# Performance work log

Measured on AMD Instinct MI355X. Metric: run time of the kernel, lower is better.

The kernel has to match this reference:

```python
import math
import numpy as np
import jax
import jax.numpy as jnp
from jax import lax

D_MODEL = 1024
BATCH = 2
SEQ = 8192
DEPTH = 2

CTX_LEN = 256
GRID_W = 64
N_EVEN = (DEPTH + 1) // 2
N_ODD = DEPTH // 2

SSD_HEADS = 16
SSD_HEAD_DIM = 64
SSD_WIDTH = SSD_HEADS * SSD_HEAD_DIM
SSD_GROUPS = 2
SSD_STATE = 128
SSD_CHUNK = 128
CONV_K = 5
CONV_CH = SSD_WIDTH + 2 * SSD_GROUPS * SSD_STATE

GLA_HEADS = 4
GLA_KEY_DIM = 128
GLA_VAL_DIM = 256
GLA_K = GLA_HEADS * GLA_KEY_DIM
GLA_V = GLA_HEADS * GLA_VAL_DIM
GLA_RANK = 16
GLA_GATE_NORMALIZER = 16.0
GLA_CHUNK = 64

E_SPLITS = (SSD_WIDTH, CONV_CH, 2 * SSD_HEADS, GLA_K, GLA_K, GLA_V, GLA_V, 2 * GLA_RANK)
E_IN = SSD_WIDTH + CONV_CH + 2 * SSD_HEADS + 2 * GLA_K + 2 * GLA_V + 2 * GLA_RANK
E_MIX = SSD_WIDTH + GLA_V

ATT_HEADS = 16
ATT_KV_HEADS = 4
ATT_GROUP = ATT_HEADS // ATT_KV_HEADS
ATT_HEAD_DIM = 128
ATT_W = ATT_HEADS * ATT_HEAD_DIM
ATT_KV_W = ATT_KV_HEADS * ATT_HEAD_DIM
WINDOW = 128
ATT_BLOCK = 128
ROPE_BASE = 10000.0
ROPE_FREQS = ATT_HEAD_DIM // 4
O_IN = 2 * ATT_KV_W + 2 * ATT_W
NORM_EPS = 1e-6


def rms_norm(t, g):
    tf = t.astype(jnp.float32)
    y = tf * lax.rsqrt(jnp.mean(tf * tf, axis=-1, keepdims=True) + NORM_EPS)
    return (y * g.astype(jnp.float32)).astype(t.dtype)


def split_cols(t, sizes):
    idx = np.cumsum(np.array(sizes))[:-1].tolist()
    return jnp.split(t, idx, axis=-1)


def _flip(t):
    return jnp.flip(t, axis=1)


def adaln(cvec, w, b):
    mod = (jnp.dot(jax.nn.silu(cvec), w) + b)[:, None, :]
    return jnp.split(mod, 3, axis=-1)


def centered_dwconv(t, w, b):
    half = (w.shape[0] - 1) // 2
    out = lax.conv_general_dilated(t, w.astype(t.dtype)[:, None, :], window_strides=(1,), padding=[(half, half)],
                                   dimension_numbers=('NWC', 'WIO', 'NWC'), feature_group_count=t.shape[-1])
    return out + b.astype(t.dtype)


def ssd_scan(xs, dt, a, bm, cm, init):
    bsz, seq, _, hd = xs.shape
    T = SSD_CHUNK
    nc = seq // T
    G, R, N = SSD_GROUPS, SSD_HEADS // SSD_GROUPS, SSD_STATE
    xdt = (xs * dt[..., None]).reshape(bsz, nc, T, G, R, hd)
    cs = jnp.cumsum((dt * a).reshape(bsz, nc, T, G, R), axis=2)
    bm = bm.reshape(bsz, nc, T, G, N)
    cm = cm.reshape(bsz, nc, T, G, N)
    incl = jnp.tril(jnp.ones((T, T), bool))[:, :, None, None]
    seg = jnp.exp(jnp.where(incl, cs[:, :, :, None] - cs[:, :, None, :], -jnp.inf))
    cb = jnp.einsum('bcign,bcjgn->bcijg', cm, bm)
    y_diag = jnp.einsum('bcijg,bcijgr,bcjgrp->bcigrp', cb, seg, xdt)
    u = jnp.einsum('bctgn,bctgr,bctgrp->bcgrpn', bm, jnp.exp(cs[:, :, -1:] - cs), xdt)
    chunk_decay = jnp.exp(cs[:, :, -1])

    def step(state, inp):
        d, uc = inp
        return d[..., None, None] * state + uc, state

    final, starts = lax.scan(step, init, (jnp.moveaxis(chunk_decay, 1, 0), jnp.moveaxis(u, 1, 0)))
    starts = jnp.moveaxis(starts, 0, 1)
    y_off = jnp.einsum('bcign,bcigr,bcgrpn->bcigrp', cm, jnp.exp(cs), starts)
    return (y_diag + y_off).reshape(bsz, seq, SSD_HEADS, hd), final


def ssd_mixer(z, xbc, dt_raw, conv_w, conv_b, dt_bias, a_log, d_skip, norm_g, init):
    bsz, seq, _ = z.shape
    xbc = jax.nn.silu(centered_dwconv(xbc, conv_w, conv_b))
    xs, bm, cm = split_cols(xbc, (SSD_WIDTH, SSD_GROUPS * SSD_STATE, SSD_GROUPS * SSD_STATE))
    xs = xs.reshape(bsz, seq, SSD_HEADS, SSD_HEAD_DIM)
    bm = bm.reshape(bsz, seq, SSD_GROUPS, SSD_STATE)
    cm = cm.reshape(bsz, seq, SSD_GROUPS, SSD_STATE)
    dt = jax.nn.softplus(dt_raw.reshape(bsz, seq, 2, SSD_HEADS) + dt_bias.astype(jnp.float32))
    a = -jnp.exp(a_log.astype(jnp.float32))
    y_f, fin_f = ssd_scan(xs, dt[:, :, 0], a[0], bm, cm, init[0])
    y_b, fin_b = ssd_scan(_flip(xs), _flip(dt[:, :, 1]), a[1], _flip(bm), _flip(cm), init[1])
    y = y_f + _flip(y_b) + d_skip.astype(jnp.float32)[:, None] * xs
    gsz = SSD_WIDTH // SSD_GROUPS
    y = y.reshape(bsz, seq, SSD_GROUPS, gsz) * jax.nn.silu(z).reshape(bsz, seq, SSD_GROUPS, gsz)
    y = rms_norm(y, norm_g.reshape(SSD_GROUPS, gsz))
    return y.reshape(bsz, seq, SSD_WIDTH), (fin_f, fin_b)


def gla_scan(q, k, v, lg, init):
    bsz, seq, nh, dk = q.shape
    dv = v.shape[-1]
    T = GLA_CHUNK
    nc = seq // T
    q = q.reshape(bsz, nc, T, nh, dk) * (dk ** -0.5)
    k = k.reshape(bsz, nc, T, nh, dk)
    v = v.reshape(bsz, nc, T, nh, dv)
    cs = jnp.cumsum(lg.reshape(bsz, nc, T, nh, dk), axis=2)
    q_dec = q * jnp.exp(cs)
    att = jnp.einsum('bcihd,bcjhd->bchij', q_dec, k * jnp.exp(-cs))
    att = jnp.where(jnp.tril(jnp.ones((T, T), bool)), att, 0.0)
    o_intra = jnp.einsum('bchij,bcjhe->bcihe', att, v)
    u = jnp.einsum('bcthd,bcthe->bchde', k * jnp.exp(cs[:, :, -1:] - cs), v)
    chunk_decay = jnp.exp(cs[:, :, -1])

    def step(state, inp):
        d, uc = inp
        return d[..., None] * state + uc, state

    final, starts = lax.scan(step, init, (jnp.moveaxis(chunk_decay, 1, 0), jnp.moveaxis(u, 1, 0)))
    starts = jnp.moveaxis(starts, 0, 1)
    o_inter = jnp.einsum('bcthd,bchde->bcthe', q_dec, starts)
    return (o_intra + o_inter).reshape(bsz, seq, nh, dv), final


def gla_mixer(q, k, v, g, g_lr, gate_w, gate_b, norm_g, init):
    bsz, seq, _ = q.shape
    lr = g_lr.reshape(bsz, seq, 2, GLA_RANK)
    logits = jnp.einsum('bldr,drk->bldk', lr, gate_w.astype(jnp.float32)) + gate_b.astype(jnp.float32)
    lg = (jax.nn.log_sigmoid(logits) / GLA_GATE_NORMALIZER).reshape(bsz, seq, 2, GLA_HEADS, GLA_KEY_DIM)
    qh = q.reshape(bsz, seq, GLA_HEADS, GLA_KEY_DIM)
    kh = k.reshape(bsz, seq, GLA_HEADS, GLA_KEY_DIM)
    vh = v.reshape(bsz, seq, GLA_HEADS, GLA_VAL_DIM)
    o_f, fin_f = gla_scan(qh, kh, vh, lg[:, :, 0], init[0])
    o_b, fin_b = gla_scan(_flip(qh), _flip(kh), _flip(vh), _flip(lg[:, :, 1]), init[1])
    o = rms_norm(o_f + _flip(o_b), norm_g.reshape(GLA_HEADS, GLA_VAL_DIM)).reshape(bsz, seq, GLA_V)
    return o * jax.nn.silu(g), (fin_f, fin_b)


def even_layer(x, xc, c, c_ctx, norm_g, mod_w, mod_b, w_in, conv_w, conv_b, dt_bias, a_log, d_skip,
               ssd_norm, gla_gate_w, gla_gate_b, gla_norm, w_out, update_ctx):
    f32 = jnp.float32

    def branch_inputs(stream, cvec):
        shift, scale, gate = adaln(cvec, mod_w, mod_b)
        h = rms_norm(stream, norm_g) * (1 + scale) + shift
        return [p.astype(f32) for p in split_cols(jnp.dot(h, w_in), E_SPLITS)], gate

    def mixers(parts, ssd_init, gla_init):
        z, xbc, dt_raw, q, k, v, g, g_lr = parts
        y_ssd, ssd_fin = ssd_mixer(z, xbc, dt_raw, conv_w, conv_b, dt_bias, a_log, d_skip, ssd_norm, ssd_init)
        y_gla, gla_fin = gla_mixer(q, k, v, g, g_lr, gla_gate_w, gla_gate_b, gla_norm, gla_init)
        return jnp.concatenate([y_ssd, y_gla], axis=-1), ssd_fin, gla_fin

    bsz = x.shape[0]
    ssd0 = jnp.zeros((bsz, SSD_GROUPS, SSD_HEADS // SSD_GROUPS, SSD_HEAD_DIM, SSD_STATE), f32)
    gla0 = jnp.zeros((bsz, GLA_HEADS, GLA_KEY_DIM, GLA_VAL_DIM), f32)
    ctx_parts, ctx_gate = branch_inputs(xc, c_ctx[None])
    y_c, ssd_fin, gla_fin = mixers(ctx_parts, (ssd0, ssd0), (gla0, gla0))
    lat_parts, lat_gate = branch_inputs(x, c)
    y, _, _ = mixers(lat_parts, ssd_fin, gla_fin)
    x = x + (lat_gate * jnp.dot(y, w_out)).astype(x.dtype)
    if update_ctx:
        xc = xc + (ctx_gate * jnp.dot(y_c, w_out)).astype(xc.dtype)
    return x, xc


def axial_rope_tables(seq):
    rows = seq // GRID_W
    row = jnp.repeat(jnp.arange(rows, dtype=jnp.float32), GRID_W)
    col = jnp.tile(jnp.arange(GRID_W, dtype=jnp.float32), rows)
    inv = 1.0 / (ROPE_BASE ** (jnp.arange(ROPE_FREQS, dtype=jnp.float32) / ROPE_FREQS))
    ang = jnp.stack([row[:, None] * inv, col[:, None] * inv], axis=1)
    return jnp.cos(ang), jnp.sin(ang)


def apply_axial_rope(t, cos, sin):
    bsz, seq, nh, dh = t.shape
    t = t.reshape(bsz, seq, nh, 2, 2, ROPE_FREQS)
    t1, t2 = t[..., 0, :], t[..., 1, :]
    cs = cos[None, :, None]
    sn = sin[None, :, None]
    return jnp.stack([t1 * cs - t2 * sn, t2 * cs + t1 * sn], axis=-2).reshape(bsz, seq, nh, dh)


def _heads(t, n):
    return t.reshape(t.shape[0], t.shape[1], n, ATT_HEAD_DIM)


def band_blocks(t, nb):
    tp = jnp.pad(t, ((0, 0), (ATT_BLOCK, ATT_BLOCK), (0, 0), (0, 0)))
    tp = tp.reshape(t.shape[0], nb + 2, ATT_BLOCK, t.shape[2], t.shape[3])
    return jnp.concatenate([tp[:, :-2], tp[:, 1:-1], tp[:, 2:]], axis=2)


def band_mask(nb, seq):
    qpos = jnp.arange(nb)[:, None] * ATT_BLOCK + jnp.arange(ATT_BLOCK)[None]
    kpos = (jnp.arange(nb)[:, None] - 1) * ATT_BLOCK + jnp.arange(3 * ATT_BLOCK)[None]
    inside = (kpos >= 0) & (kpos < seq)
    return (jnp.abs(qpos[:, :, None] - kpos[:, None, :]) <= WINDOW) & inside[:, None, :]


def attend_with_sink(qb, key_sets, sink):
    scores = []
    for k, _, mask in key_sets:
        spec = 'bnqhgd,bnkhd->bnhgqk' if k.ndim == 5 else 'bnqhgd,bkhd->bnhgqk'
        s = jnp.einsum(spec, qb, k)
        if mask is not None:
            s = jnp.where(mask[None, :, None, None], s, -jnp.inf)
        scores.append(s)
    sink_l = sink.reshape(ATT_KV_HEADS, ATT_GROUP)[None, None, :, :, None, None]
    m = sink_l
    for s in scores:
        m = jnp.maximum(m, jnp.max(s, axis=-1, keepdims=True))
    denom = jnp.exp(sink_l - m)[..., 0]
    out = 0.0
    for s, (_, v, _) in zip(scores, key_sets):
        p = jnp.exp(s - m)
        denom = denom + jnp.sum(p, axis=-1)
        spec = 'bnhgqk,bnkhd->bnqhgd' if v.ndim == 5 else 'bnhgqk,bkhd->bnqhgd'
        out = out + jnp.einsum(spec, p, v)
    return out / jnp.moveaxis(denom, -1, 2)[..., None]


def odd_layer(x, xc, c, c_ctx, norm_g, mod_w, mod_b, w_in, q_norm, k_norm, sink, w_out, update_ctx):
    f32 = jnp.float32
    bsz, seq, _ = x.shape
    n_ctx = xc.shape[1]
    scale = ATT_HEAD_DIM ** -0.5
# ... rest of the reference not shown
```

## Files before the change

### kernel.hip

```cpp
#include <hip/hip_runtime.h>
#include <hip/hip_cooperative_groups.h>
#include <stdint.h>
#include <math.h>
#include <cstdio>
namespace cg = cooperative_groups;
#ifndef PROBE_SKIP
#define PROBE_SKIP 0
#endif
#ifndef PROBE_MASK
#define PROBE_MASK 0u
#endif

typedef unsigned short bf16_t;
#define DEV __device__ __forceinline__

DEV float bf2f(bf16_t v) { return __uint_as_float(((unsigned)v) << 16); }
typedef float f32x2_t __attribute__((ext_vector_type(2))); typedef __bf16 bf16x2_t __attribute__((ext_vector_type(2)));
DEV unsigned pk2(float lo, float hi) { const f32x2_t v = {lo, hi}; const bf16x2_t b = __builtin_convertvector(v, bf16x2_t); return __builtin_bit_cast(unsigned, b); }
DEV bf16_t f2bf(float f) { return (bf16_t)(pk2(f, 0.f) & 0xffffu); }
DEV float fexp(float x) { return __builtin_amdgcn_exp2f(x * 1.4426950408889634f); }
DEV float siluf(float x) { return x / (1.f + fexp(-x)); }
DEV float silu_fast(float x) { return x * __builtin_amdgcn_rcpf(1.f + fexp(-x)); }
DEV float softplusf(float x) { return x > 20.f ? x : log1pf(fexp(x)); }
DEV float logsigmoidf(float x) { return fminf(x, 0.f) - log1pf(fexp(-fabsf(x))); }
// ... 44 lines not shown

__host__ __device__ __forceinline__ int lds_byte(int r, int c) { const int st = (r >> 4) * 2 + (c >> 5), rr = r & 15, cc = c & 31, ob = rr * 64 + cc * 2; return st * 1024 + (ob ^ (((ob >> 9) & 1) << 5)); }
__host__ __device__ __forceinline__ void stage_rc(int b, int& R, int& C) { const int st = b / 1024, sb = b % 1024, swz = sb ^ (((sb >> 9) & 1) << 5); R = (st >> 1) * 16 + swz / 64; C = (st & 1) * 32 + (swz % 64) / 2; }
__host__ __device__ __forceinline__ int perm32(int rho) { const int n = rho >> 4, i = rho & 15; return 8 * (i >> 2) + 4 * n + (i & 3); }

struct Unit { int pm, pn; };
struct Gemm { const bf16_t* A; const bf16_t* Bt; int M, N, K; };

struct StaticOrder {
    int nM, nN, nwg, G, c;
    __host__ __device__ void init(int M, int N, int G_, int c_) { nM = M / BM; nN = N / BM; nwg = nM * nN; G = G_; c = c_; }
    __host__ __device__ bool next(int i, Unit& u) const {
        const long L = (long)i * G + c; if (L >= nwg) return false;
        int wgid = (int)L; { const int q = nwg / NXCD, r = nwg % NXCD, xcd = wgid % NXCD, off = wgid / NXCD; wgid = (xcd < r ? xcd * (q + 1) : r * (q + 1) + (xcd - r) * q) + off; }
        const int nig = WGM * nN, gid = wgid / nig, fm = gid * WGM, gsz = (nM - fm) < WGM ? (nM - fm) : WGM;
        u.pm = fm + ((wgid % nig) % gsz); u.pn = (wgid % nig) / gsz; return true;
    }
    __device__ __forceinline__ void a_ready(const Unit&) const {}
    __device__ __forceinline__ void done(const Unit&) const {}
};
__device__ __forceinline__ unsigned cvt_pk_bf16(float lo, float hi) { unsigned r; asm volatile("v_cvt_pk_bf16_f32 %0, %1, %2" : "=v"(r) : "v"(lo), "v"(hi)); return r; }
__device__ __forceinline__ float silu_e(float x) { return x * __builtin_amdgcn_rcpf(1.f + fexp(-x)); }

__device__ __forceinline__ void store_unit_bf16(const f32x4 (&acc)[2][2][4][2], bf16_t* base, int ld, int colt, bool act, const Unit& u, int wr, int wc, int fr, int fq) {
    const int row0 = u.pm * BM + wr * 64 + fr; const int col0 = colt + wc * 32 + 8 * fq;
#pragma unroll
    for (int ai = 0; ai < 2; ++ai)
#pragma unroll
        for (int m = 0; m < 4; ++m) { bf16_t* rowp = base + (size_t)(row0 + ai * HALF + m * 16) * ld + col0;
#pragma unroll
            for (int bj = 0; bj < 2; ++bj) { f32x4 v0 = acc[ai][bj][m][0], v1 = acc[ai][bj][m][1];
                if (act) { v0 = (f32x4){silu_e(v0[0]), silu_e(v0[1]), silu_e(v0[2]), silu_e(v0[3])}; v1 = (f32x4){silu_e(v1[0]), silu_e(v1[1]), silu_e(v1[2]), silu_e(v1[3])}; }
                u32x4 w; w.x = cvt_pk_bf16(v0[0], v0[1]); w.y = cvt_pk_bf16(v0[2], v0[3]); w.z = cvt_pk_bf16(v1[0], v1[1]); w.w = cvt_pk_bf16(v1[2], v1[3]);
                *(u32x4*)(rowp + bj * HALF) = w; } }
}
struct EpiProj0 {
    static constexpr bool PERM = true, AFTER_DRAIN = false;
    bf16_t *Y0, *XBC, *Q0, *K0, *V0; float* DTLR;
    __device__ __forceinline__ void operator()(const f32x4 (&acc)[2][2][4][2], const Unit& u, int wr, int wc, int fr, int fq) const {
        const int pn = u.pn;
        if (pn == 22) {
            if (wc < 2) { const int row0 = u.pm * BM + wr * 64 + fr;
#pragma unroll
                for (int ai = 0; ai < 2; ++ai)
#pragma unroll
                    for (int m = 0; m < 4; ++m) { float* rp = DTLR + (size_t)(row0 + ai * HALF + m * 16) * 64 + wc * 32 + 8 * fq; *(f32x4*)rp = acc[ai][0][m][0]; *(f32x4*)(rp + 4) = acc[ai][0][m][1]; } }
            return;
        }
        bf16_t* base; int ld, colt; bool act = false;
        if (pn < 8) { base = Y0; ld = 2048; colt = pn * 256; act = true; }
        else if (pn < 14) { base = XBC; ld = 1536; colt = (pn - 8) * 256; }
        else if (pn < 16) { base = Q0; ld = 512; colt = (pn - 14) * 256; }
        else if (pn < 18) { base = K0; ld = 512; colt = (pn - 16) * 256; }
        else { base = V0; ld = 1024; colt = (pn - 18) * 256; }
        store_unit_bf16(acc, base, ld, colt, act, u, wr, wc, fr, fq);
    }
};
struct EpiProj1 {
    static constexpr bool PERM = true, AFTER_DRAIN = false;
    bf16_t *K1, *V1, *Q1, *G1; const float *qn, *kn, *rope; PG8_LAS float* part;
    __device__ __forceinline__ void operator()(const f32x4 (&acc)[2][2][4][2], const Unit& u, int wr, int wc, int fr, int fq) const {
        const int pn = u.pn; bf16_t* base; int ld, colt; bool act = false;
        if (pn < 2) { base = K1; ld = 512; colt = pn * 256; }
        else if (pn < 4) { base = V1; ld = 512; colt = (pn - 2) * 256; }
        else if (pn < 12) { base = Q1; ld = 2048; colt = (pn - 4) * 256; }
        else { base = G1; ld = 2048; colt = (pn - 12) * 256; act = true; }
        const bool isk = pn < 2, isq = pn >= 4 && pn < 12;
        if (!(isk || isq)) { store_unit_bf16(acc, base, ld, colt, act, u, wr, wc, fr, fq); return; }
#pragma unroll
        for (int ai = 0; ai < 2; ++ai)
#pragma unroll
            for (int m = 0; m < 4; ++m)
#pragma unroll
                for (int bj = 0; bj < 2; ++bj) { const f32x4 x0 = acc[ai][bj][m][0], x1 = acc[ai][bj][m][1];
                    float s = (x0[0] * x0[0] + x0[1] * x0[1]) + (x0[2] * x0[2] + x0[3] * x0[3]) + (x1[0] * x1[0] + x1[1] * x1[1]) + (x1[2] * x1[2] + x1[3] * x1[3]);
                    s += __shfl_xor(s, 16); s += __shfl_xor(s, 32);
                    if (fq == 0) part[(ai * HALF + wr * 64 + m * 16 + fr) * 8 + bj * 4 + wc] = s; }
        asm volatile("s_waitcnt lgkmcnt(0)" ::: "memory"); __builtin_amdgcn_s_barrier(); asm volatile("" ::: "memory");
        const int a = wc >> 1, f0 = 16 * (wc & 1) + 4 * fq;
        const float* gn = (isq ? qn : kn) + a * 64 + f0;
        const f32x4 g0 = *(const f32x4*)gn, g1 = *(const f32x4*)(gn + 32);
        const float osc = isq ? 0.08838834764831845f * 1.4426950408889634f : 1.f;
        const int col0 = colt + wc * 32 + 8 * fq;
#pragma unroll
        for (int ai = 0; ai < 2; ++ai)
#pragma unroll
            for (int m = 0; m < 4; ++m) { const int rowl = ai * HALF + wr * 64 + m * 16 + fr, row = u.pm * BM + rowl, t = row & 8191, pos = a ? (t & 63) : (t >> 6);
                const f32x4 cs = *(const f32x4*)(rope + pos * 32 + f0), sn = *(const f32x4*)(rope + 4096 + pos * 32 + f0);
                bf16_t* rowp = base + (size_t)row * ld + col0;
#pragma unroll
                for (int bj = 0; bj < 2; ++bj) { const f32x4 p4 = *(const PG8_LAS f32x4*)(part + rowl * 8 + bj * 4);
                    const float rstd = __builtin_amdgcn_rsqf(((p4[0] + p4[1]) + (p4[2] + p4[3])) * (1.f / 128.f) + 1e-6f) * osc;
                    const f32x4 t1 = acc[ai][bj][m][0] * g0 * rstd, t2 = acc[ai][bj][m][1] * g1 * rstd;
                    const f32x4 o1 = t1 * cs - t2 * sn, o2 = t2 * cs + t1 * sn;
                    u32x4 w; w.x = cvt_pk_bf16(o1[0], o1[1]); w.y = cvt_pk_bf16(o1[2], o1[3]); w.z = cvt_pk_bf16(o2[0], o2[1]); w.w = cvt_pk_bf16(o2[2], o2[3]);
                    *(u32x4*)(rowp + bj * HALF) = w; } }
    }
};
struct EpiResid {
    static constexpr bool PERM = false, AFTER_DRAIN = false;
    const float* res; float* out; const float* mod; bool do_store;
    __device__ __forceinline__ void operator()(const f32x4 (&acc)[2][2][4][2], const Unit& u, int wr, int wc, int fr, int fq) const {
        const int b = (u.pm * BM) / 8192; const float* gate = mod + b * 3072 + 2048;
        const int col0 = u.pn * BM + wc * 32 + 4 * fq;
        f32x4 gv[2][2];
#pragma unroll
        for (int bj = 0; bj < 2; ++bj)
#pragma unroll
            for (int n = 0; n < 2; ++n) gv[bj][n] = *(const f32x4*)(gate + col0 + bj * HALF + n * 16);
#pragma unroll
        for (int ai = 0; ai < 2; ++ai)
#pragma unroll
            for (int m = 0; m < 4; ++m) { const size_t off = (size_t)(u.pm * BM + ai * HALF + wr * 64 + m * 16 + fr) * 1024 + col0;
#pragma unroll
                for (int bj = 0; bj < 2; ++bj)
#pragma unroll
                    for (int n = 0; n < 2; ++n) { const f32x4 r = *(const f32x4*)(res + off + bj * HALF + n * 16); const f32x4 ov_ = r + gv[bj][n] * acc[ai][bj][m][n]; if (do_store) *(f32x4*)(out + off + bj * HALF + n * 16) = ov_; } }
    }
};
template <class Epi, class Sched, bool ALIGN_EPI = false, bool SP2 = false>
__device__ __forceinline__ void gemm_phase(PG8_LAS unsigned char* lds, const Gemm g, const Sched& S, const Epi& E) {
    const int tid = threadIdx.x, wid = __builtin_amdgcn_readfirstlane(tid >> 6), lane = tid & 63, wr = wid >> 2, wc = wid & 3, fr = lane & 15, fq = lane >> 4;
    const int K = g.K, nt = K / BK;
    unsigned voffA[2], voffB[2];
#pragma unroll
    for (int i = 0; i < 2; ++i) { int R, C; stage_rc(tid * 16 + i * 8192, R, C); const int Rb = Epi::PERM ? ((R & ~31) + perm32(R & 31)) : R;
        voffA[i] = (unsigned)(R * K + C) * 2u; voffB[i] = (unsigned)(Rb * K + C) * 2u; }
    const size_t kstep = (size_t)(BK * 2);
    const size_t hstep = (size_t)HALF * K * 2;
    const size_t tstep = 2 * hstep;
    const unsigned ldsw = (unsigned)wid * 1024u;
    const int aoff = lds_byte(wr * 64 + fr, fq * 8), boff = lds_byte(wc * 32 + fr, fq * 8);
#define PG8_SA(b, h) (((b) * 2 + (h)) * HTB)
#define PG8_SB(b, h) ((4 + (b) * 2 + (h)) * HTB)
#define PG8_STAGE(bufoff, gbase, voff) do { _Pragma("unroll") for (int _i = 0; _i < 2; ++_i) \
        __builtin_amdgcn_global_load_lds((const unsigned*)((const char*)(gbase) + (voff)[_i]), (PG8_LAS unsigned*)(lds + (bufoff) + ldsw + _i * 8192), 16, 0, 0); } while (0)
#define PG8_LDA(dst, b, h) do { _Pragma("unroll") for (int m = 0; m < 4; ++m) _Pragma("unroll") for (int k = 0; k < 2; ++k) dst[m][k] = *(const PG8_LAS bf16x8*)(lds + PG8_SA(b, h) + aoff + m * 2048 + k * 1024); } while (0)
#define PG8_LDB(dst, b, h) do { _Pragma("unroll") for (int n = 0; n < 2; ++n) _Pragma("unroll") for (int k = 0; k < 2; ++k) dst[n][k] = *(const PG8_LAS bf16x8*)(lds + PG8_SB(b, h) + boff + n * 2048 + k * 1024); } while (0)
#define PG8_MMA(ai, bj, At, Bt) do { __builtin_amdgcn_s_setprio(1); _Pragma("unroll") for (int m = 0; m < 4; ++m) _Pragma("unroll") for (int n = 0; n < 2; ++n) _Pragma("unroll") for (int k = 0; k < 2; ++k) \
        acc[ai][bj][m][n] = __builtin_amdgcn_mfma_f32_16x16x32_bf16(Bt[n][k], At[m][k], acc[ai][bj][m][n], 0, 0, 0); __builtin_amdgcn_s_setprio(0); } while (0)
#define PG8_WAIT_V(n) asm volatile("s_waitcnt vmcnt(" #n ")" ::: "memory")
#define PG8_WAIT_L(n) asm volatile("s_waitcnt lgkmcnt(" #n ")" ::: "memory")
#define PG8_BAR __builtin_amdgcn_s_barrier()
#define PG8_SCHED __builtin_amdgcn_sched_barrier(0)
    Unit cur, nxt; int ui = 0;
    if (!S.next(0, cur)) return;
    f32x4 acc[2][2][4][2];
#pragma unroll
    for (int a = 0; a < 2; ++a)
#pragma unroll
        for (int b = 0; b < 2; ++b)
#pragma unroll
            for (int m = 0; m < 4; ++m)
#pragma unroll
                for (int n = 0; n < 2; ++n) acc[a][b][m][n] = (f32x4){0.f, 0.f, 0.f, 0.f};
    bf16x8 At[4][2], B0[2][2], B1[2][2];
    const char* cA = (const char*)g.A + (size_t)cur.pm * tstep; const char* cB = (const char*)g.Bt + (size_t)cur.pn * tstep;
    S.a_ready(cur);
    if constexpr (SP2) {
        PG8_STAGE(PG8_SB(0, 0), cB, voffB); PG8_STAGE(PG8_SB(0, 1), cB + hstep, voffB); PG8_STAGE(PG8_SA(0, 0), cA, voffA); PG8_STAGE(PG8_SA(0, 1), cA + hstep, voffA);
        if (wr == 1) PG8_BAR;
        PG8_WAIT_V(2); PG8_BAR;
        PG8_STAGE(PG8_SB(1, 0), cB + kstep, voffB); PG8_STAGE(PG8_SA(1, 0), cA + kstep, voffA); PG8_STAGE(PG8_SB(1, 1), cB + hstep + kstep, voffB);
        PG8_WAIT_V(6); PG8_BAR;
    } else {
        PG8_STAGE(PG8_SB(0, 0), cB, voffB); PG8_STAGE(PG8_SA(0, 0), cA, voffA); PG8_STAGE(PG8_SB(0, 1), cB + hstep, voffB); PG8_STAGE(PG8_SA(0, 1), cA + hstep, voffA);
        if (wr == 1) PG8_BAR;
        PG8_WAIT_V(4); PG8_BAR;
        PG8_STAGE(PG8_SB(1, 0), cB + kstep, voffB); PG8_STAGE(PG8_SA(1, 0), cA + kstep, voffA); PG8_STAGE(PG8_SB(1, 1), cB + hstep + kstep, voffB);
        PG8_WAIT_V(6); PG8_BAR;
    }
    for (;;) {
        const bool has_next = S.next(ui + 1, nxt);
        const char* nA = has_next ? (const char*)g.A + (size_t)nxt.pm * tstep : cA; const char* nB = has_next ? (const char*)g.Bt + (size_t)nxt.pn * tstep : cB;
        for (int t = 0; t < nt; t += 2) {
            const bool last = (t == nt - 2);
            const char* a1 = cA + (size_t)(t + 1) * kstep;
            const char* a2 = last ? nA : cA + (size_t)(t + 2) * kstep; const char* b2 = last ? nB : cB + (size_t)(t + 2) * kstep;
            const char* a3 = a2 + kstep; const char* b3 = b2 + kstep;
// ... 95 lines not shown
    v4u o; o.x = pk2(s[0 * 33], s[1 * 33]); o.y = pk2(s[2 * 33], s[3 * 33]); o.z = pk2(s[4 * 33], s[5 * 33]); o.w = pk2(s[6 * 33], s[7 * 33]);
    const int drow = headbase >= 0 ? headbase + qk_pos((n0 & 127) + n) : drow0 + n;
    *(v4u*)(WT + (size_t)drow * K + k0 + 8 * c) = o; }
  LDS_WAIT(); asm volatile("" ::: "memory");
}
DEV void prologue_phase(const Params& p, LAS unsigned char* lds) {
  const int tid = threadIdx.x, lane = tid & 63, wave = tid >> 6;
  unsigned char* ws = p.ws;
  float* MOD = (float*)(ws + WS_MOD);
  {
    LAS float* sc = (LAS float*)lds;
    LAS float* part = (LAS float*)(lds + 12288);
    for (int i = tid; i < 3072; i += 512) { const int v = i >> 10, k = i & 1023; const float cv = v < 2 ? p.in[1][v * 1024 + k] : p.in[3][k]; sc[i] = siluf(cv); }
    __syncthreads();
    for (int task = blockIdx.x; task < 96; task += gridDim.x) {
      const int l = task / 48, n0 = (task % 48) * 64; const float* w = l ? p.in[19] : p.in[5]; const float* bb = l ? p.in[20] : p.in[6];
      const int col = tid & 63, ks = tid >> 6;
      float a0 = 0.f, a1 = 0.f, a2 = 0.f;
#pragma unroll 8
      for (int k = ks * 128; k < ks * 128 + 128; ++k) { const float wv = w[(size_t)k * 3072 + n0 + col]; a0 += sc[k] * wv; a1 += sc[1024 + k] * wv; a2 += sc[2048 + k] * wv; }
      part[(ks * 3 + 0) * 64 + col] = a0; part[(ks * 3 + 1) * 64 + col] = a1; part[(ks * 3 + 2) * 64 + col] = a2;
      __syncthreads();
      if (tid < 192) { const int v = tid >> 6; float s = bb[n0 + col];
#pragma unroll
        for (int q = 0; q < 8; ++q) s += part[(q * 3 + v) * 64 + col];
        MOD[(l * 3 + v) * 3072 + n0 + col] = s; }
      __syncthreads();
    }
  }
  if (blockIdx.x == gridDim.x - 1) { float* rope = (float*)(ws + WS_ROPE);
    for (int idx = tid; idx < 4096; idx += 512) { const int pos = idx >> 5, f = idx & 31; const float inv = 1.0f / powf(10000.f, (float)f / 32.f); const float ang = (float)pos * inv; rope[idx] = cosf(ang); rope[4096 + idx] = sinf(ang); } }
  { v4u* z = (v4u*)(ws + WS_W1T + (size_t)E_IN * 1024 * 2); const v4u zero = {0u, 0u, 0u, 0u};
    for (int i = blockIdx.x * 512 + tid; i < (E_INP - E_IN) * 1024 * 2 / 16; i += gridDim.x * 512) z[i] = zero; }
  __syncthreads();
  {
    LAS float* scr = (LAS float*)(lds + wave * 16384);
    const int gw = blockIdx.x * NWAVES + wave, NGW = gridDim.x * NWAVES;
    constexpr int I1 = 16 * 178;
    for (int it = gw; it < I1; it += NGW) { const int kb = it / 178, nb = it % 178; transpose_item(p.in[7], 1024, E_IN, 64 * kb, 32 * nb, (bf16_t*)(ws + WS_W1T), w1_dest_row(32 * nb), scr, lane); }
  }
}
DEV void late_weights(const Params& p, LAS unsigned char* lds, int vblock, int nvblocks) {
  const int lane = threadIdx.x & 63, wave = threadIdx.x >> 6; unsigned char* ws = p.ws;
  LAS float* scr = (LAS float*)(lds + wave * 16384);
  constexpr int I2 = 32 * 32, I3 = 16 * 160, I4 = 32 * 32;
  for (int it = vblock * NWAVES + wave; it < I2 + I3 + I4; it += nvblocks * NWAVES) {
    int r = it;
    if (r < I2) { const int kb = r / 32, nb = r % 32; transpose_item(p.in[17], 2048, 1024, 64 * kb, 32 * nb, (bf16_t*)(ws + WS_W2T), 32 * nb, scr, lane); continue; } r -= I2;
    if (r < I3) { const int kb = r / 160, nb = r % 160, n0 = 32 * nb; const bool qk = n0 < 512 || (n0 >= 1024 && n0 < 3072);
      transpose_item(p.in[21], 1024, O_IN, 64 * kb, n0, (bf16_t*)(ws + WS_W3T), n0, scr, lane, qk ? (n0 & ~127) : -1); continue; } r -= I3;
    { const int kb = r / 32, nb = r % 32; transpose_item(p.in[25], 2048, 1024, 64 * kb, 32 * nb, (bf16_t*)(ws + WS_W4T), 32 * nb, scr, lane); }
  }
}
DEV void prep_phase(const float* xlat, const float* xctx, const float* g, const float* mod, bf16_t* H) {
  const int lane = threadIdx.x & 63, wave = threadIdx.x >> 6;
  for (int row = blockIdx.x * NWAVES + wave; row < MA; row += gridDim.x * NWAVES) {
    const float* src = row < ML ? xlat + (size_t)row * D : xctx + (size_t)(row - ML) * D;
    const float* m = mod + row_vec(row) * 3072;
    f32x4 v[4]; float ss = 0.f;
#pragma unroll
    for (int j = 0; j < 4; ++j) { v[j] = *(const f32x4*)(src + 4 * lane + 256 * j); ss += (v[j].x * v[j].x + v[j].y * v[j].y) + (v[j].z * v[j].z + v[j].w * v[j].w); }
    const float rstd = rsqrtf(wave_sum(ss) * (1.f / D) + EPS);
#pragma unroll
    for (int j = 0; j < 4; ++j) { const int k = 4 * lane + 256 * j;
      const f32x4 gg = *(const f32x4*)(g + k), sc = *(const f32x4*)(m + 1024 + k), sh = *(const f32x4*)(m + k);
      const f32x4 o = v[j] * rstd * gg * (sc + 1.f) + sh;
      *(unsigned long long*)(H + (size_t)row * D + k) = (unsigned long long)pk2(o.x, o.y) | ((unsigned long long)pk2(o.z, o.w) << 32); }
  }
}
template <class F> DEV void small_gemm(const bf16_t* A, int lda, const bf16_t* Bt, int ldb, int K, int Mrows, int Ncols, F f) {
  const int lane = threadIdx.x & 63, wid = threadIdx.x >> 6, mt = wid >> 2, nt = wid & 3, r = lane & 15, q = lane >> 4;
  const int ntn = Ncols / 64, ntasks = (Mrows / 32) * ntn;
  for (int task = blockIdx.x; task < ntasks; task += gridDim.x) {
    const int row0 = (task / ntn) * 32 + mt * 16, col0 = (task % ntn) * 64 + nt * 16;
    const bf16_t* ap = A + (size_t)(row0 + r) * lda + 8 * q; const bf16_t* bp = Bt + (size_t)(col0 + r) * ldb + 8 * q;
    f32x4 acc = {0.f, 0.f, 0.f, 0.f};
#pragma unroll 8
    for (int k = 0; k < K; k += 32) { const bf16x8 a = *(const bf16x8*)(ap + k), b = *(const bf16x8*)(bp + k); acc = __builtin_amdgcn_mfma_f32_16x16x32_bf16(a, b, acc, 0, 0, 0); }
#pragma unroll
    for (int j = 0; j < 4; ++j) f(row0 + q * 4 + j, col0 + r, acc[j]);
  }
}

DEV void qknorm_phase(bf16_t* Q1, bf16_t* K1, const float* qn, const float* kn, const float* rope, bool wr) {
  const int lane = threadIdx.x & 63, wave = threadIdx.x >> 6, hl = lane >> 4, d0 = (lane & 15) * 8;
  const float scale = 0.08838834764831845f * 1.4426950408889634f;
  float gq[8], gk[8];
#pragma unroll
  for (int e = 0; e < 8; ++e) { gq[e] = qn[d0 + e] * scale; gk[e] = kn[d0 + e]; }
  const int ax = d0 >> 6, sgn = (d0 >> 5) & 1, f0 = d0 & 31;
  for (int row = blockIdx.x * NWAVES + wave; row < MA; row += gridDim.x * NWAVES) {
    const bool lat = row < ML;
    v4u raw[5];
    raw[0] = *(const v4u*)(K1 + (size_t)row * 512 + hl * 128 + d0);
    if (lat) {
#pragma unroll
      for (int g = 0; g < 4; ++g) raw[1 + g] = *(const v4u*)(Q1 + (size_t)row * 2048 + (g * 4 + hl) * 128 + d0);
    }
    float cs[8], sn[8];
    if (lat) { const int t = row % SEQ, pos = ax ? (t & 63) : (t >> 6);
      const f32x4 c0 = *(const f32x4*)(rope + pos * 32 + f0), c1 = *(const f32x4*)(rope + pos * 32 + f0 + 4), s0 = *(const f32x4*)(rope + 4096 + pos * 32 + f0), s1 = *(const f32x4*)(rope + 4096 + pos * 32 + f0 + 4);
      cs[0] = c0.x; cs[1] = c0.y; cs[2] = c0.z; cs[3] = c0.w; cs[4] = c1.x; cs[5] = c1.y; cs[6] = c1.z; cs[7] = c1.w;
      sn[0] = s0.x; sn[1] = s0.y; sn[2] = s0.z; sn[3] = s0.w; sn[4] = s1.x; sn[5] = s1.y; sn[6] = s1.z; sn[7] = s1.w; }
    const int ng = lat ? 5 : 1;
#pragma unroll
    for (int g = 0; g < 5; ++g) {
      if (g < ng) {
        const v4u rv = raw[g];
        float v[8] = {__uint_as_float(rv.x << 16), __uint_as_float(rv.x & 0xffff0000u), __uint_as_float(rv.y << 16), __uint_as_float(rv.y & 0xffff0000u), __uint_as_float(rv.z << 16), __uint_as_float(rv.z & 0xffff0000u), __uint_as_float(rv.w << 16), __uint_as_float(rv.w & 0xffff0000u)};
        float ss = 0.f;
#pragma unroll
        for (int e = 0; e < 8; ++e) ss += v[e] * v[e];
        ss += __shfl_xor(ss, 1); ss += __shfl_xor(ss, 2); ss += __shfl_xor(ss, 4); ss += __shfl_xor(ss, 8);
        const float rstd = rsqrtf(ss * (1.f / 128.f) + EPS);
#pragma unroll
        for (int e = 0; e < 8; ++e) v[e] *= rstd * (g == 0 ? gk[e] : gq[e]);
        if (lat) {
#pragma unroll
          for (int e = 0; e < 8; ++e) { const float o = __shfl_xor(v[e], 4); v[e] = sgn ? (v[e] * cs[e] + o * sn[e]) : (v[e] * cs[e] - o * sn[e]); }
        }
        v4u ov; ov.x = pk2(v[0], v[1]); ov.y = pk2(v[2], v[3]); ov.z = pk2(v[4], v[5]); ov.w = pk2(v[6], v[7]);
        if (wr) { if (g == 0) *(v4u*)(K1 + (size_t)row * 512 + hl * 128 + d0) = ov; else *(v4u*)(Q1 + (size_t)row * 2048 + ((g - 1) * 4 + hl) * 128 + d0) = ov; }
      }
    }
  }
}
typedef short s16x4 __attribute__((ext_vector_type(4)));
DEV s16x4 tr_read(const LAS bf16_t* p) { return __builtin_bit_cast(s16x4, __builtin_amdgcn_ds_read_tr16_b64_v4i16((LAS s16x4*)p)); }
DEV void attn_phase(bf16_t* Q1, const bf16_t* K1, const bf16_t* V1, const bf16_t* G1, const float* sink, const float* qn, const float* kn, LAS unsigned char* lds, bool wr) {
  constexpr int KP = 136, VP = 144;
  LAS bf16_t* Ks = (LAS bf16_t*)lds;
  LAS bf16_t* Vs = (LAS bf16_t*)(lds + 2 * 64 * KP * 2);
  LAS float* dsc = (LAS float*)(lds + 2 * 64 * KP * 2 + 2 * 64 * VP * 2);
  const int tid = threadIdx.x, lane = tid & 63, wid = tid >> 6, r = lane & 15, Qd = lane >> 4;
  float mb;
  { float a = fmaxf(fabsf(qn[lane]), fabsf(qn[64 + lane])), b = fmaxf(fabsf(kn[lane]), fabsf(kn[64 + lane]));
#pragma unroll
    for (int o = 1; o < 64; o <<= 1) { a = fmaxf(a, __shfl_xor(a, o)); b = fmaxf(b, __shfl_xor(b, o)); }
    mb = a * b * 11.313708498984761f * 1.4426950408889634f; }
  for (int task = virt_block(); task < 1024; task += gridDim.x) {
    const int b = task >> 9, kvh = (task >> 7) & 3, qt = task & 127;
    const int hq = kvh * 4 + (wid >> 1), qoff = (wid & 1) * 32;
    const size_t qrow0 = (size_t)b * SEQ + qt * 64 + qoff;
    bf16x8 qf[2][4];
#pragma unroll
    for (int m = 0; m < 2; ++m)
#pragma unroll
      for (int ks = 0; ks < 4; ++ks) qf[m][ks] = *(const bf16x8*)(Q1 + (qrow0 + 16 * m + r) * 2048 + hq * 128 + ks * 32 + 8 * Qd);
    const int tlo = (2 - qt) > 0 ? (2 - qt) : 0, thi = (129 - qt) < 4 ? (129 - qt) : 4, nband = thi - tlo + 1, ntile = nband + 4;
    const int skey = tid >> 4, sch = tid & 15;
    float gk[8];
    { const int dA = ((sch >> 2) >> 1) * 64 + 16 * ((sch >> 2) & 1) + 4 * (sch & 3); const f32x4 ga = *(const f32x4*)(kn + dA), gb_ = *(const f32x4*)(kn + dA + 32);
      gk[0] = ga.x; gk[1] = ga.y; gk[2] = ga.z; gk[3] = ga.w; gk[4] = gb_.x; gk[5] = gb_.y; gk[6] = gb_.z; gk[7] = gb_.w; }
    v4u kreg[2], vreg[2];
#define TILE_ROW0(i) ((i) < nband ? (size_t)b * SEQ + (size_t)(qt - 2 + tlo + (i)) * 64 : (size_t)ML + b * CTXL + ((i) - nband) * 64)
#define LOAD_TILE(i) do { const size_t r0_ = TILE_ROW0(i); _Pragma("unroll") for (int h_ = 0; h_ < 2; ++h_) { const size_t go_ = (r0_ + skey + 32 * h_) * 512 + kvh * 128 + sch * 8; kreg[h_] = *(const v4u*)(K1 + go_); vreg[h_] = *(const v4u*)(V1 + go_); } } while (0)
#define STORE_TILE(buf, ti) do { const bool ctx_ = (ti) >= nband; _Pragma("unroll") for (int h_ = 0; h_ < 2; ++h_) { v4u kw_ = kreg[h_]; \
      if (ctx_) { float v_[8] = {__uint_as_float(kw_.x << 16), __uint_as_float(kw_.x & 0xffff0000u), __uint_as_float(kw_.y << 16), __uint_as_float(kw_.y & 0xffff0000u), __uint_as_float(kw_.z << 16), __uint_as_float(kw_.z & 0xffff0000u), __uint_as_float(kw_.w << 16), __uint_as_float(kw_.w & 0xffff0000u)}; \
        float ss_ = 0.f; _Pragma("unroll") for (int e_ = 0; e_ < 8; ++e_) ss_ += v_[e_] * v_[e_]; \
        ss_ += __shfl_xor(ss_, 1); ss_ += __shfl_xor(ss_, 2); ss_ += __shfl_xor(ss_, 4); ss_ += __shfl_xor(ss_, 8); \
        const float rs_ = rsqrtf(ss_ * (1.f / 128.f) + EPS); _Pragma("unroll") for (int e_ = 0; e_ < 8; ++e_) v_[e_] *= rs_ * gk[e_]; \
        kw_.x = pk2(v_[0], v_[1]); kw_.y = pk2(v_[2], v_[3]); kw_.z = pk2(v_[4], v_[5]); kw_.w = pk2(v_[6], v_[7]); } \
      *(LAS v4u*)(Ks + (buf) * 64 * KP + (skey + 32 * h_) * KP + sch * 8) = kw_; *(LAS v4u*)(Vs + (buf) * 64 * VP + (skey + 32 * h_) * VP + sch * 8) = vreg[h_]; } } while (0)
    LOAD_TILE(0);
    __syncthreads();
    STORE_TILE(0, 0);
// ... 562 lines not shown
__device__ __forceinline__ XcdBarrier xcd_barrier_post(unsigned* bar, volatile LAS unsigned* st) {
    XcdBarrier b; b.bar = bar; b.x = xb_xcc_id(); b.st = st;
    if (threadIdx.x == 0) (void)xb_add(&bar[XB_XCNT(b.x)], 1u);
    return b;
}
__device__ __forceinline__ void xcd_barrier_complete(unsigned* bar, unsigned x, unsigned& nloc, unsigned& nx) {
    const unsigned G = gridDim.x * gridDim.y * gridDim.z;
    unsigned sum, cnt, mine, sp = 0u;
    for (;;) {
        sum = 0u; cnt = 0u; mine = 0u;
#pragma unroll
        for (unsigned j = 0; j < 16; ++j) { const unsigned c = xb_ld(&bar[XB_XCNT(j)]); sum += c; cnt += (c > 0u) ? 1u : 0u; mine = (j == x) ? c : mine; }
        if (sum == G) break;
        __builtin_amdgcn_s_sleep(1);
        if ((++sp & 255u) == 0u) { if (xb_ld(&bar[XB_TMO])) break; if (sp > XB_SPIN_CAP) { atomicAdd(&bar[XB_TMO], 1u); break; } }
    }
    nloc = mine > 0u ? mine : 1u; nx = cnt > 0u ? cnt : 1u;
}

__device__ __forceinline__ void xcd_barrier(const XcdBarrier& b) {
    asm volatile("s_waitcnt vmcnt(0)" ::: "memory");
    __syncthreads();
    if (threadIdx.x == 0) {
        unsigned* bar = b.bar;
        __builtin_amdgcn_s_waitcnt(0);
        unsigned nloc = b.st[0], nx = b.st[1];
        if (nloc == 0u) { xcd_barrier_complete(bar, b.x, nloc, nx); b.st[0] = nloc; b.st[1] = nx; }
        const unsigned old = xb_add(&bar[XB_XSUB(b.x)], 1u);
        const unsigned gen = old / nloc;
        if (old + 1u == (gen + 1u) * nloc) {
            __builtin_amdgcn_fence(__ATOMIC_RELEASE, "agent");
            asm volatile("s_waitcnt vmcnt(0)" ::: "memory");
            const unsigned og = xb_add(&bar[XB_TOP], 1u);
            const unsigned tg = og / nx;
            if (og + 1u == (tg + 1u) * nx) xb_add(&bar[XB_TOPGEN], 1u);
            else XB_SPIN(xb_ld(&bar[XB_TOPGEN]) == tg, bar);
            __builtin_amdgcn_fence(__ATOMIC_ACQUIRE, "agent");
            xb_add(&bar[XB_XGEN(b.x)], 1u);
            asm volatile("s_waitcnt vmcnt(0)" ::: "memory");
        } else {
            XB_SPIN(xb_ld(&bar[XB_XGEN(b.x)]) == gen, bar);
            __builtin_amdgcn_fence(__ATOMIC_ACQUIRE, "agent");
            asm volatile("s_waitcnt vmcnt(0)" ::: "memory");
        }
    }
    __syncthreads();
}

__global__ void __launch_bounds__(NWAVES * 64, 2) mega(Params p) {
  extern __shared__ __attribute__((aligned(16))) unsigned char lds_raw[];
  LAS unsigned char* lds = (LAS unsigned char*)lds_raw;
  volatile LAS unsigned* MISC = (volatile LAS unsigned*)(lds + MISC_OFF);
  if (threadIdx.x < 16) MISC[threadIdx.x] = 0u;
  __syncthreads();
  XcdBarrier bar = xcd_barrier_post((unsigned*)(p.ws + WS_CTL), MISC + 8);
  unsigned char* ws = p.ws;
  float* MOD = (float*)(ws + WS_MOD);
  bf16_t* H0 = (bf16_t*)p.out; float* X1 = p.out;
  const int lo = p.ph_lo, hi = p.ph_hi;
#define IN(k) (lo <= (k) && (k) < hi)
#define SEAM(k) do { if ((k) + 1 < hi) xcd_barrier(bar); } while (0)
#define PH(k, ...) if (IN(k)) { if ((PROBE_MASK >> (k)) & 1u) { const bool wr = (p.rep < 0); (void)wr; __VA_ARGS__; xcd_barrier(bar); } { const bool wr = true; (void)wr; __VA_ARGS__; } SEAM(k); }
  PH(0, prologue_phase(p, lds))
  PH(1, prep_phase(p.in[0], p.in[2], p.in[4], MOD, H0))
  PH(2, {
    pg8::Gemm g{H0, (const bf16_t*)(ws + WS_W1T), MA, E_INP, D}; pg8::StaticOrder S; S.init(MA, E_INP, gridDim.x, (int)blockIdx.x);
    pg8::EpiProj0 E{(bf16_t*)(ws + WS_Y0), (bf16_t*)(ws + WS_XBC), (bf16_t*)(ws + WS_Q0), (bf16_t*)(ws + WS_K0), (bf16_t*)(ws + WS_V0), (float*)(ws + WS_DTLR)};
    pg8::gemm_phase<pg8::EpiProj0, pg8::StaticOrder, true, true>(lds, g, S, E); })
  PH(3, ssd_prep_phase((const bf16_t*)(ws + WS_XBC), p.in[8], p.in[9], (bf16_t*)p.out, (const float*)(ws + WS_DTLR), p.in[10], p.in[11], (float*)((char*)p.out + DO_SDT), (float*)((char*)p.out + DO_SCS), (float*)(ws + WS_SDEC)))
  PH(4, { ssd_u_phase((const bf16_t*)p.out, (const float*)((char*)p.out + DO_SDT), (const float*)((char*)p.out + DO_SCS), (bf16_t*)(ws + WS_STATE), lds);
    { const int nbusy = (NCH * 4) % (int)gridDim.x, nfree = (int)gridDim.x - nbusy;
      const int vb_ = virt_block(); if (vb_ >= nbusy || nfree <= 0) { __syncthreads(); late_weights(p, lds, nfree > 0 ? vb_ - nbusy : vb_, nfree > 0 ? nfree : (int)gridDim.x); } } })
  PH(5, ssd_scan_phase((bf16_t*)(ws + WS_STATE), (const float*)(ws + WS_SDEC), wr))
  PH(6, { ssd_y_phase((const bf16_t*)p.out, (const float*)((char*)p.out + DO_SDT), (const float*)((char*)p.out + DO_SCS), (const bf16_t*)(ws + WS_STATE), p.in[12], (bf16_t*)(ws + WS_Y0), (float*)(ws + WS_SSQ), lds, wr);
    if (wr) gla_cs_phase((const float*)(ws + WS_DTLR), p.in[14], p.in[15], (h16_t*)ws, (h16_t*)p.out, (float*)(ws + WS_GDEC), lds, (unsigned*)(ws + WS_CTL) + CW_CSQ); })
  PH(8, gla_u_phase((const bf16_t*)(ws + WS_K0), (const bf16_t*)(ws + WS_V0), (const h16_t*)ws, (const h16_t*)p.out, (bf16_t*)(ws + WS_STATE), lds))
  PH(9, gla_scan_phase((bf16_t*)(ws + WS_STATE), (const float*)(ws + WS_GDEC), wr))
  PH(10, gla_o_phase((const bf16_t*)(ws + WS_Q0), (const bf16_t*)(ws + WS_K0), (const bf16_t*)(ws + WS_V0), (const h16_t*)ws, (const h16_t*)p.out, (const bf16_t*)(ws + WS_STATE), p.in[16], (const float*)(ws + WS_SSQ), p.in[13], (bf16_t*)(ws + WS_Y0), lds, wr))
  PH(11, {
    pg8::Gemm g{(const bf16_t*)(ws + WS_Y0), (const bf16_t*)(ws + WS_W2T), ML, D, 2048}; pg8::StaticOrder S; S.init(ML, D, gridDim.x, (int)blockIdx.x);
    pg8::EpiResid E{p.in[0], X1, MOD, true};
    pg8::gemm_phase<pg8::EpiResid, pg8::StaticOrder, true, true>(lds, g, S, E);
    const float* ctx = p.in[2]; float* XC1 = (float*)(ws + WS_XC1); const float* gate = MOD + 2 * 3072 + 2048;
    small_gemm((const bf16_t*)(ws + WS_Y0) + (size_t)ML * 2048, 2048, (const bf16_t*)(ws + WS_W2T), 2048, 2048, MC, D,
               [=](int m, int n, float v) { XC1[(size_t)m * D + n] = ctx[(size_t)m * D + n] + gate[n] * v; }); })
  PH(12, prep_phase(X1, (const float*)(ws + WS_XC1), p.in[18], MOD + 3 * 3072, (bf16_t*)(ws + WS_H1)))
  PH(13, {
    pg8::Gemm g{(const bf16_t*)(ws + WS_H1), (const bf16_t*)(ws + WS_W3T), ML, O_IN, D}; pg8::StaticOrder S; S.init(ML, O_IN, gridDim.x, (int)blockIdx.x);
    pg8::EpiProj1 E{(bf16_t*)(ws + WS_K1), (bf16_t*)(ws + WS_V1), (bf16_t*)(ws + WS_Q1), (bf16_t*)(ws + WS_G1), p.in[22], p.in[23], (const float*)(ws + WS_ROPE), (LAS float*)(lds + 131072)};
    pg8::gemm_phase<pg8::EpiProj1, pg8::StaticOrder, true, true>(lds, g, S, E);
    bf16_t* K1 = (bf16_t*)(ws + WS_K1); bf16_t* V1 = (bf16_t*)(ws + WS_V1);
    small_gemm((const bf16_t*)(ws + WS_H1) + (size_t)ML * D, D, (const bf16_t*)(ws + WS_W3T), D, D, MC, 1024,
               [=](int m, int n, float v) { if (n < 512) K1[(size_t)(ML + m) * 512 + n] = f2bf(v); else V1[(size_t)(ML + m) * 512 + (n - 512)] = f2bf(v); }); })
  PH(15, attn_phase((bf16_t*)(ws + WS_Q1), (const bf16_t*)(ws + WS_K1), (const bf16_t*)(ws + WS_V1), (const bf16_t*)(ws + WS_G1), p.in[24], p.in[22], p.in[23], lds, wr))
  PH(16, {
    pg8::Gemm g{(const bf16_t*)(ws + WS_Q1), (const bf16_t*)(ws + WS_W4T), ML, D, 2048}; pg8::StaticOrder S; S.init(ML, D, gridDim.x, (int)blockIdx.x);
    pg8::EpiResid E{X1, p.out, MOD + 3 * 3072, wr};
    pg8::gemm_phase<pg8::EpiResid, pg8::StaticOrder, true, true>(lds, g, S, E); })
#undef PH
#undef IN
#undef SEAM
}
extern "C" void kernel_launch(void* const* d_in, const int* in_sizes, int n_in, void* d_out, int out_size, void* d_ws, size_t ws_size, hipStream_t stream) {
  static int grid_blocks = 0;
  if (!grid_blocks) {
    int dev = 0, cus = 0, per_cu = 0;
    hipGetDevice(&dev);
    hipDeviceGetAttribute(&cus, hipDeviceAttributeMultiprocessorCount, dev);
    hipFuncSetAttribute((const void*)mega, hipFuncAttributeMaxDynamicSharedMemorySize, LDS_BYTES);
    hipOccupancyMaxActiveBlocksPerMultiprocessor(&per_cu, (const void*)mega, NWAVES * 64, LDS_BYTES);
    if (per_cu < 1) { fprintf(stderr, "kernel_launch: occupancy query says %d blocks per CU\n", per_cu); per_cu = 1; }
    if (per_cu > 1) per_cu = 1;
    grid_blocks = cus * per_cu;
  }
  hipMemsetAsync((char*)d_ws + WS_CTL, 0, 64 * 1024, stream);
  Params base{};
  for (int i = 0; i < 26; ++i) base.in[i] = (const float*)d_in[i];
  base.out = (float*)d_out; base.ws = (unsigned char*)d_ws;
  auto launch = [&](int lo, int hi) {
    Params p = base; p.ph_lo = lo; p.ph_hi = hi; p.rep = (int)PROBE_MASK; void* args[] = {&p};
    hipError_t e = hipLaunchCooperativeKernel((const void*)mega, dim3(grid_blocks), dim3(NWAVES * 64), args, LDS_BYTES, stream);
    if (e != hipSuccess) fprintf(stderr, "cooperative launch failed: %s (grid %d)\n", hipGetErrorString(e), grid_blocks);
  };
  launch(0, 17);
}
```

Before: 1.181 ms.

## Split-K the context small GEMM across waves and roll the QK-norm epilogue loop

The context-row GEMM after the even-layer output projection now splits K across the 8 waves of a block. Each wave computes a 32x64 tile over its K slice, and the partial sums are reduced through LDS, replacing the old scheme where each wave did a 16x16 tile over the full K. This aims to shorten the serial K loop and give each wave more MFMA-level parallelism, at the cost of LDS traffic and two extra block barriers. Separately, the QK-norm/RoPE epilogue rolls its m loop with a register shift-window, probably to cut code size or register pressure, at the risk of extra register moves.

After: 1.159 ms. No clear change (-1.8%).

```diff
diff --git a/kernel.hip b/kernel.hip
--- a/kernel.hip
+++ b/kernel.hip
@@ -150,19 +150,33 @@
         const f32x4 g0 = *(const f32x4*)gn, g1 = *(const f32x4*)(gn + 32);
         const float osc = isq ? 0.08838834764831845f * 1.4426950408889634f : 1.f;
         const int col0 = colt + wc * 32 + 8 * fq;
+        f32x4 w_[2][2][4][2];
 #pragma unroll
         for (int ai = 0; ai < 2; ++ai)
 #pragma unroll
-            for (int m = 0; m < 4; ++m) { const int rowl = ai * HALF + wr * 64 + m * 16 + fr, row = u.pm * BM + rowl, t = row & 8191, pos = a ? (t & 63) : (t >> 6);
+            for (int bj = 0; bj < 2; ++bj)
+#pragma unroll
+                for (int m = 0; m < 4; ++m) { w_[ai][bj][m][0] = acc[ai][bj][m][0]; w_[ai][bj][m][1] = acc[ai][bj][m][1]; }
+#pragma unroll 1
+        for (int m = 0; m < 4; ++m) {
+#pragma unroll
+            for (int ai = 0; ai < 2; ++ai) { const int rowl = ai * HALF + wr * 64 + m * 16 + fr, row = u.pm * BM + rowl, t = row & 8191, pos = a ? (t & 63) : (t >> 6);
                 const f32x4 cs = *(const f32x4*)(rope + pos * 32 + f0), sn = *(const f32x4*)(rope + 4096 + pos * 32 + f0);
                 bf16_t* rowp = base + (size_t)row * ld + col0;
 #pragma unroll
                 for (int bj = 0; bj < 2; ++bj) { const f32x4 p4 = *(const PG8_LAS f32x4*)(part + rowl * 8 + bj * 4);
                     const float rstd = __builtin_amdgcn_rsqf(((p4[0] + p4[1]) + (p4[2] + p4[3])) * (1.f / 128.f) + 1e-6f) * osc;
-                    const f32x4 t1 = acc[ai][bj][m][0] * g0 * rstd, t2 = acc[ai][bj][m][1] * g1 * rstd;
+                    const f32x4 t1 = w_[ai][bj][0][0] * g0 * rstd, t2 = w_[ai][bj][0][1] * g1 * rstd;
                     const f32x4 o1 = t1 * cs - t2 * sn, o2 = t2 * cs + t1 * sn;
                     u32x4 w; w.x = cvt_pk_bf16(o1[0], o1[1]); w.y = cvt_pk_bf16(o1[2], o1[3]); w.z = cvt_pk_bf16(o2[0], o2[1]); w.w = cvt_pk_bf16(o2[2], o2[3]);
                     *(u32x4*)(rowp + bj * HALF) = w; } }
+#pragma unroll
+            for (int ai = 0; ai < 2; ++ai)
+#pragma unroll
+                for (int bj = 0; bj < 2; ++bj)
+#pragma unroll
+                    for (int n = 0; n < 2; ++n) { w_[ai][bj][0][n] = w_[ai][bj][1][n]; w_[ai][bj][1][n] = w_[ai][bj][2][n]; w_[ai][bj][2][n] = w_[ai][bj][3][n]; }
+        }
     }
 };
 struct EpiResid {
@@ -424,6 +438,46 @@
   }
 }
 
+template <class F> DEV void small_gemm_splitk(const bf16_t* A, int lda, const bf16_t* Bt, int ldb, int K, int Mrows, int Ncols, LAS unsigned char* lds, F f) {
+  const int tid = threadIdx.x, lane = tid & 63, wid = tid >> 6, r = lane & 15, q = lane >> 4;
+  LAS float* red = (LAS float*)lds;
+  const int ntn = Ncols / 64, ntasks = (Mrows / 32) * ntn, kw = K / 8;
+  for (int task = virt_block(); task < ntasks; task += gridDim.x) {
+    const int row0 = (task / ntn) * 32, col0 = (task % ntn) * 64;
+    const bf16_t* ap = A + (size_t)(row0 + r) * lda + wid * kw + 8 * q; const bf16_t* bp = Bt + (size_t)(col0 + r) * ldb + wid * kw + 8 * q;
+    f32x4 acc[2][4];
+#pragma unroll
+    for (int mt = 0; mt < 2; ++mt)
+#pragma unroll
+      for (int nt = 0; nt < 4; ++nt) acc[mt][nt] = (f32x4){0.f, 0.f, 0.f, 0.f};
+#pragma unroll 4
+    for (int k = 0; k < kw; k += 32) {
+      bf16x8 a[2], b[4];
+#pragma unroll
+      for (int mt = 0; mt < 2; ++mt) a[mt] = *(const bf16x8*)(ap + (size_t)(16 * mt) * lda + k);
+#pragma unroll
+      for (int nt = 0; nt < 4; ++nt) b[nt] = *(const bf16x8*)(bp + (size_t)(16 * nt) * ldb + k);
+#pragma unroll
+      for (int mt = 0; mt < 2; ++mt)
+#pragma unroll
+        for (int nt = 0; nt < 4; ++nt) acc[mt][nt] = __builtin_amdgcn_mfma_f32_16x16x32_bf16(a[mt], b[nt], acc[mt][nt], 0, 0, 0);
+    }
+    __syncthreads();
+#pragma unroll
+    for (int mt = 0; mt < 2; ++mt)
+#pragma unroll
+      for (int nt = 0; nt < 4; ++nt)
+#pragma unroll
+        for (int j = 0; j < 4; ++j) red[wid * 2048 + (16 * mt + 4 * q + j) * 64 + 16 * nt + r] = acc[mt][nt][j];
+    __syncthreads();
+#pragma unroll
+    for (int o = 0; o < 4; ++o) { const int e = tid + 512 * o; float s = 0.f;
+#pragma unroll
+      for (int w = 0; w < 8; ++w) s += red[w * 2048 + e];
+      f(row0 + (e >> 6), col0 + (e & 63), s); }
+  }
+}
+
 DEV void qknorm_phase(bf16_t* Q1, bf16_t* K1, const float* qn, const float* kn, const float* rope, bool wr) {
   const int lane = threadIdx.x & 63, wave = threadIdx.x >> 6, hl = lane >> 4, d0 = (lane & 15) * 8;
   const float scale = 0.08838834764831845f * 1.4426950408889634f;
@@ -1152,7 +1206,7 @@
     pg8::EpiResid E{p.in[0], X1, MOD, true};
     pg8::gemm_phase<pg8::EpiResid, pg8::StaticOrder, true, true>(lds, g, S, E);
     const float* ctx = p.in[2]; float* XC1 = (float*)(ws + WS_XC1); const float* gate = MOD + 2 * 3072 + 2048;
-    small_gemm((const bf16_t*)(ws + WS_Y0) + (size_t)ML * 2048, 2048, (const bf16_t*)(ws + WS_W2T), 2048, 2048, MC, D,
+    small_gemm_splitk((const bf16_t*)(ws + WS_Y0) + (size_t)ML * 2048, 2048, (const bf16_t*)(ws + WS_W2T), 2048, 2048, MC, D, lds,
                [=](int m, int n, float v) { XC1[(size_t)m * D + n] = ctx[(size_t)m * D + n] + gate[n] * v; }); })
   PH(12, prep_phase(X1, (const float*)(ws + WS_XC1), p.in[18], MOD + 3 * 3072, (bf16_t*)(ws + WS_H1)))
   PH(13, {
```
